# Kernel tuning notes

Measured on AMD Instinct MI355X. Metric: run time of the kernel, lower is better.

Reference implementation:

```python
import math
import jax, jax.numpy as jnp
from jax import lax
import numpy as np

D_MODEL = 2048
BATCH = 1
SEQ = 16384
DEPTH = 2

EPS = 1e-6
D_MIX = D_MODEL
GDN_HEADS = 8
GDN_DK = 128
GDN_DV = 128
GDN_CONV = 4
GDN_CHUNK = 64
MLA_HEADS = 4
MLA_Q_RANK = 448
MLA_KV_RANK = 128
MLA_NOPE = 128
MLA_ROPE = 64
MLA_DV = 128
MLA_BLOCK = 128
ROPE_THETA = 10000.0
SWA_HEADS = 8
SWA_KV_HEADS = 2
SWA_DH = 64
SWA_WINDOW = 128
D_FF = 5632
FFN_CONV = 3

GDN_QK = GDN_HEADS * GDN_DK
GDN_V = GDN_HEADS * GDN_DV
MLA_OUT = MLA_HEADS * MLA_DV
SWA_OUT = SWA_HEADS * SWA_DH
SWA_KV = SWA_KV_HEADS * SWA_DH
IN_SIZES = (GDN_QK, GDN_QK, GDN_V, GDN_V, GDN_HEADS, GDN_HEADS,
            MLA_Q_RANK, MLA_KV_RANK, MLA_ROPE,
            SWA_OUT, SWA_KV, SWA_KV)
D_IN = int(sum(IN_SIZES))
IN_SPLITS = tuple(int(s) for s in np.cumsum(IN_SIZES)[:-1])
N_MOD = 6


def rmsnorm(x, w):
    xf = x.astype(jnp.float32)
    y = xf * lax.rsqrt(jnp.mean(xf * xf, axis=-1, keepdims=True) + EPS)
    return (y * w.astype(jnp.float32)).astype(x.dtype)


def l2norm(x):
    xf = x.astype(jnp.float32)
    return xf * lax.rsqrt(jnp.sum(xf * xf, axis=-1, keepdims=True) + EPS)


def causal_dwconv(x, w):
    K = w.shape[0]
    S = x.shape[1]
    xp = jnp.pad(x, ((0, 0), (K - 1, 0), (0, 0)))
    return sum(xp[:, j:j + S] * w[j] for j in range(K))


def rope(x, positions):
    half = x.shape[-1] // 2
    inv = ROPE_THETA ** (-jnp.arange(half, dtype=jnp.float32) / half)
    ang = positions.astype(jnp.float32)[..., None, None] * inv
    cos, sin = jnp.cos(ang), jnp.sin(ang)
    xf = x.astype(jnp.float32)
    x1, x2 = xf[..., :half], xf[..., half:]
    return jnp.concatenate([x1 * cos - x2 * sin, x2 * cos + x1 * sin], axis=-1).astype(x.dtype)


def alibi_slopes(n):
    return 2.0 ** (-8.0 * (jnp.arange(n, dtype=jnp.float32) + 1.0) / n)


def gated_delta_rule_chunked(q, k, v, g, beta):
    B, S, H, DK = q.shape
    DV = v.shape[-1]
    C = GDN_CHUNK
    N = S // C

    def chunks(t):
        t = t.astype(jnp.float32).reshape((B, N, C, H) + t.shape[3:])
        return jnp.moveaxis(t, 3, 1)

    q = chunks(q) * (DK ** -0.5)
    k = chunks(k)
    v = chunks(v)
    beta = chunks(beta)
    gc = jnp.cumsum(chunks(g), axis=-1)
    incl = jnp.tril(jnp.ones((C, C), bool))
    strict = jnp.tril(jnp.ones((C, C), bool), -1)
    diff = gc[..., :, None] - gc[..., None, :]
    decay = jnp.where(incl, jnp.exp(jnp.where(incl, diff, 0.0)), 0.0)
    k_beta = k * beta[..., None]
    kk = jnp.einsum('bhnid,bhnjd->bhnij', k_beta, k)
    a_mat = jnp.eye(C, dtype=jnp.float32) + jnp.where(strict, kk * decay, 0.0)
    u = lax.linalg.triangular_solve(a_mat, v * beta[..., None], left_side=True, lower=True,
                                    unit_diagonal=True)
    w = lax.linalg.triangular_solve(a_mat, k_beta * jnp.exp(gc)[..., None], left_side=True,
                                    lower=True, unit_diagonal=True)
    qk = jnp.einsum('bhnid,bhnjd->bhnij', q, k) * decay
    q_dec = q * jnp.exp(gc)[..., None]
    k_tail = k * jnp.exp(gc[..., -1:] - gc)[..., None]
    g_tot = jnp.exp(gc[..., -1])
    xs = tuple(jnp.moveaxis(t, 2, 0) for t in (u, w, qk, q_dec, k_tail, g_tot))

    def step(state, inp):
        u_n, w_n, qk_n, qd_n, kt_n, gt_n = inp
        v_new = u_n - jnp.einsum('bhck,bhkv->bhcv', w_n, state)
        o_n = (jnp.einsum('bhck,bhkv->bhcv', qd_n, state)
               + jnp.einsum('bhij,bhjv->bhiv', qk_n, v_new))
        state = state * gt_n[..., None, None] + jnp.einsum('bhck,bhcv->bhkv', kt_n, v_new)
        return state, o_n

    s0 = jnp.zeros((B, H, DK, DV), jnp.float32)
    _, o = lax.scan(step, s0, xs)
    return o.transpose(1, 0, 3, 2, 4).reshape(B, S, H, DV)


def gdn_mixer(q, k, v, z, a, b, conv_w, a_log, dt_bias, norm_w):
    B, S, _ = q.shape
    qkv = jax.nn.silu(causal_dwconv(jnp.concatenate([q, k, v], axis=-1), conv_w))
    q, k, v = jnp.split(qkv, (GDN_QK, 2 * GDN_QK), axis=-1)
    q = l2norm(q.reshape(B, S, GDN_HEADS, GDN_DK))
    k = l2norm(k.reshape(B, S, GDN_HEADS, GDN_DK))
    v = v.reshape(B, S, GDN_HEADS, GDN_DV)
    g = -jnp.exp(a_log.astype(jnp.float32)) * jax.nn.softplus(
        a.astype(jnp.float32) + dt_bias.astype(jnp.float32))
    beta = jax.nn.sigmoid(b.astype(jnp.float32))
    o = gated_delta_rule_chunked(q, k, v, g, beta)
    o = rmsnorm(o, norm_w) * jax.nn.silu(z.astype(jnp.float32).reshape(B, S, GDN_HEADS, GDN_DV))
    return o.reshape(B, S, GDN_V).astype(z.dtype)


def mla_mixer(c_q, c_kv, k_rope_raw, positions, q_norm_w, w_uq, kv_norm_w, w_ukv):
    B, S, _ = c_q.shape
    H = MLA_HEADS
    dqk = MLA_NOPE + MLA_ROPE
    q = (rmsnorm(c_q, q_norm_w) @ w_uq).reshape(B, S, H, dqk)
    q = jnp.concatenate([q[..., :MLA_NOPE], rope(q[..., MLA_NOPE:], positions)], axis=-1)
    q = q * (dqk ** -0.5)
    kv = (rmsnorm(c_kv, kv_norm_w) @ w_ukv).reshape(B, S, H, MLA_NOPE + MLA_DV)
    k_nope, v = kv[..., :MLA_NOPE], kv[..., MLA_NOPE:]
    k_pe = rope(k_rope_raw[:, :, None, :], positions)
    k = jnp.concatenate([k_nope, jnp.broadcast_to(k_pe, (B, S, H, MLA_ROPE))], axis=-1)
    nb = S // MLA_BLOCK
    q_blocks = q.reshape(B, nb, MLA_BLOCK, H, dqk).transpose(1, 0, 2, 3, 4)
    key_idx = jnp.arange(S)

    def block(args):
        qb, n = args
        s = jnp.einsum('bqhd,bkhd->bhqk', qb, k).astype(jnp.float32)
        q_idx = n * MLA_BLOCK + jnp.arange(MLA_BLOCK)
        s = jnp.where(key_idx[None, :] <= q_idx[:, None], s, -jnp.inf)
        p = jax.nn.softmax(s, axis=-1).astype(v.dtype)
        return jnp.einsum('bhqk,bkhd->bqhd', p, v)

    out = lax.map(block, (q_blocks, jnp.arange(nb)))
    return out.transpose(1, 0, 2, 3, 4).reshape(B, S, MLA_OUT)


def swa_mixer(q, k, v, sinks):
    B, S, _ = q.shape
    W = SWA_WINDOW
    nb = S // W
    G = SWA_HEADS // SWA_KV_HEADS
    qb = q.reshape(B, nb, W, SWA_KV_HEADS, G, SWA_DH)
    kb = k.reshape(B, nb, W, SWA_KV_HEADS, SWA_DH)
    vb = v.reshape(B, nb, W, SWA_KV_HEADS, SWA_DH)

    def with_prev(t):
        prev = jnp.concatenate([jnp.zeros_like(t[:, :1]), t[:, :-1]], axis=1)
        return jnp.concatenate([prev, t], axis=2)

    kk, vv = with_prev(kb), with_prev(vb)
    s = jnp.einsum('bnqhgd,bnkhd->bnhgqk', qb, kk).astype(jnp.float32) * (SWA_DH ** -0.5)
    qi = jnp.arange(W)[:, None]
    kj = jnp.arange(2 * W)[None, :]
    dist = (qi + W - kj).astype(jnp.float32)
    key_pos = jnp.arange(nb)[:, None] * W - W + kj
    valid = ((dist >= 0) & (dist < W))[None] & (key_pos >= 0)[:, None, :]
    slopes = alibi_slopes(SWA_HEADS).reshape(SWA_KV_HEADS, G)
    s = s - slopes[:, :, None, None] * dist
    s = jnp.where(valid[None, :, None, None], s, -jnp.inf)
    sink = jnp.broadcast_to(sinks.astype(jnp.float32).reshape(SWA_KV_HEADS, G)[:, :, None, None],
                            s.shape[:-1] + (1,))
    p = jax.nn.softmax(jnp.concatenate([s, sink], axis=-1), axis=-1)[..., :-1]
    o = jnp.einsum('bnhgqk,bnkhd->bnqhgd', p.astype(v.dtype), vv)
    return o.reshape(B, S, SWA_OUT)


def setup_inputs(seed: int = 0) -> dict:
    key = jax.random.key(seed)
    ks = jax.random.split(key, 24)
    f32 = jnp.float32
    L = DEPTH

    def nrm(k, shape, scale):
        return jax.random.normal(k, shape, f32) * scale

    def gain(k, shape):
        return 1.0 + 0.05 * jax.random.normal(k, shape, f32)

    x = nrm(ks[0], (BATCH, SEQ, D_MODEL), 1.0)
    c = nrm(ks[1], (BATCH, D_MODEL), 1.0)
    start = jax.random.randint(ks[2], (BATCH, 1), 0, 1024, jnp.int32)
    positions = start + jnp.arange(SEQ, dtype=jnp.int32)[None, :]
    dt = jnp.exp(jax.random.uniform(ks[11], (L, GDN_HEADS), f32, math.log(1e-3), math.log(1e-1)))
    return {
        'x': x,
        'c': c,
        'positions': positions,
        'ada_w': nrm(ks[3], (L, D_MODEL, N_MOD * D_MODEL), 0.5 * D_MODEL ** -0.5),
        'ada_b': nrm(ks[4], (L, N_MOD * D_MODEL), 0.02),
        'mix_pre_norm': gain(ks[5], (L, D_MODEL)),
        'mix_post_norm': gain(ks[6], (L, D_MODEL)),
        'w_in': nrm(ks[7], (L, D_MODEL, D_IN), D_MODEL ** -0.5),
        'w_out': nrm(ks[8], (L, D_MIX, D_MODEL), D_MIX ** -0.5),
        'gdn_conv': nrm(ks[9], (L, GDN_CONV, 2 * GDN_QK + GDN_V), GDN_CONV ** -0.5),
        'gdn_a_log': jnp.log(jax.random.uniform(ks[10], (L, GDN_HEADS), f32, 1.0, 16.0)),
        'gdn_dt_bias': dt + jnp.log(-jnp.expm1(-dt)),
        'gdn_norm': gain(ks[12], (L, GDN_DV)),
        'mla_q_norm': gain(ks[13], (L, MLA_Q_RANK)),
        'mla_w_uq': nrm(ks[14], (L, MLA_Q_RANK, MLA_HEADS * (MLA_NOPE + MLA_ROPE)), MLA_Q_RANK ** -0.5),
        'mla_kv_norm': gain(ks[15], (L, MLA_KV_RANK)),
        'mla_w_ukv': nrm(ks[16], (L, MLA_KV_RANK, MLA_HEADS * (MLA_NOPE + MLA_DV)), MLA_KV_RANK ** -0.5),
        'swa_sinks': nrm(ks[17], (L, SWA_HEADS), 1.0),
        'ffn_pre_norm': gain(ks[18], (L, D_MODEL)),
        'ffn_post_norm': gain(ks[19], (L, D_MODEL)),
        'ffn_w_up': nrm(ks[20], (L, D_MODEL, 2 * D_FF), D_MODEL ** -0.5),
        'ffn_conv': nrm(ks[21], (L, FFN_CONV, 2 * D_FF), FFN_CONV ** -0.5),
        'ffn_conv_b': nrm(ks[22], (L, 2 * D_FF), 0.02),
        'ffn_w_down': nrm(ks[23], (L, D_FF, D_MODEL), D_FF ** -0.5),
    }


# ... rest of the reference not shown
```

## Files before the change

### kernel.hip

```cpp
#include <hip/hip_runtime.h>
#include <hip/hip_cooperative_groups.h>
#include <cstdio>
#include <cstdint>
namespace cg = cooperative_groups;

#define DI __device__ __forceinline__
typedef unsigned short bf16_t;
typedef short bf16x8 __attribute__((ext_vector_type(8)));
typedef float f32x2 __attribute__((ext_vector_type(2)));
typedef float f32x4 __attribute__((ext_vector_type(4)));
typedef float f32x16 __attribute__((ext_vector_type(16)));
typedef unsigned u32x2 __attribute__((ext_vector_type(2)));
typedef unsigned u32x4 __attribute__((ext_vector_type(4)));
typedef __bf16 bf2_t __attribute__((ext_vector_type(2)));

constexpr int S_ = 16384, D_ = 2048, DINP = 5632, DFF = 5632, DFF2 = 11264;
constexpr int NT = 512;
constexpr float EPS = 1e-6f;
constexpr float LOG2E = 1.4426950408889634f;

constexpr size_t OFF_CTRL = 0;
constexpr size_t OFF_MODP = 4096;
constexpr size_t OFF_XBAR = OFF_MODP + (size_t)2 * 16 * 12288 * 4;
constexpr size_t OFF_W = 2097152;
// ... 349 lines not shown
#pragma unroll
      for (int e = 0; e < 16; ++e) y[e] = 0.f;
#pragma unroll
      for (int j = 0; j < 4; ++j) { const int row = tabs - 3 + j;
        if (row >= 0) { const u32x4 v0 = *(const u32x4*)(proj + (size_t)row * DINP + cb), v1 = *(const u32x4*)(proj + (size_t)row * DINP + cb + 8);
          float xv[16]; unpack8(v0, xv); unpack8(v1, xv + 8); const float* cw = P.gdn_conv + ((size_t)l * 4 + j) * 3072 + cb;
#pragma unroll
          for (int e4 = 0; e4 < 4; ++e4) { const f32x4 wv = *(const f32x4*)(cw + 4 * e4); y[4 * e4] += wv.x * xv[4 * e4]; y[4 * e4 + 1] += wv.y * xv[4 * e4 + 1]; y[4 * e4 + 2] += wv.z * xv[4 * e4 + 2]; y[4 * e4 + 3] += wv.w * xv[4 * e4 + 3]; } } }
#pragma unroll
      for (int e = 0; e < 16; ++e) y[e] = silu_f(y[e]);
      if (X < 2) { float ss = 0.f;
#pragma unroll
        for (int e = 0; e < 16; ++e) ss += y[e] * y[e];
        ss += __shfl_xor(ss, 1); ss += __shfl_xor(ss, 2); ss += __shfl_xor(ss, 4);
        const float rn = rsqrtf(ss + EPS) * (X == 0 ? 0.08838834764831845f : 1.f);
#pragma unroll
        for (int e = 0; e < 16; ++e) y[e] *= rn; }
      if (X == 0) {
        u32x4 p0 = {pack2(y[0], y[1]), pack2(y[2], y[3]), pack2(y[4], y[5]), pack2(y[6], y[7])}, p1 = {pack2(y[8], y[9]), pack2(y[10], y[11]), pack2(y[12], y[13]), pack2(y[14], y[15])};
        *(u32x4*)(qb16 + t * 272 + part * 32) = p0; *(u32x4*)(qb16 + t * 272 + part * 32 + 16) = p1;
#pragma unroll
        for (int b = 0; b < 4; ++b) { u32x2 pk = {pack2(y[4 * b] * egct, y[4 * b + 1] * egct), pack2(y[4 * b + 2] * egct, y[4 * b + 3] * egct)};
          *(u32x2*)(Qd + t * 128 + 32 * (part >> 1) + 8 * b + 4 * (part & 1)) = pk; }
      } else if (X == 1) {
        u32x4 p0 = {pack2(y[0], y[1]), pack2(y[2], y[3]), pack2(y[4], y[5]), pack2(y[6], y[7])}, p1 = {pack2(y[8], y[9]), pack2(y[10], y[11]), pack2(y[12], y[13]), pack2(y[14], y[15])};
        *(u32x4*)(kb16 + t * 272 + part * 32) = p0; *(u32x4*)(kb16 + t * 272 + part * 32 + 16) = p1;
#pragma unroll
        for (int e4 = 0; e4 < 4; ++e4) { f32x4 v = {y[4 * e4], y[4 * e4 + 1], y[4 * e4 + 2], y[4 * e4 + 3]}; *(f32x4*)(kf + t * 128 + part * 16 + 4 * e4) = v; }
#pragma unroll
        for (int e = 0; e < 16; ++e) Kt[(part * 16 + e) * 64 + pjt] = f2bf(y[e] * ktl);
      } else {
#pragma unroll
        for (int e4 = 0; e4 < 4; ++e4) { f32x4 v = {y[4 * e4], y[4 * e4 + 1], y[4 * e4 + 2], y[4 * e4 + 3]}; *(f32x4*)(vf + t * 128 + part * 16 + 4 * e4) = v; }
      }
    }
    { const int cb = C_AZ + hh * 128 + part * 16; const u32x4 v0 = *(const u32x4*)(proj + (size_t)tabs * DINP + cb), v1 = *(const u32x4*)(proj + (size_t)tabs * DINP + cb + 8);
      float zv[16]; unpack8(v0, zv); unpack8(v1, zv + 8);
#pragma unroll
      for (int e = 0; e < 16; ++e) Zt[(part * 16 + e) * 64 + t] = f2bf(silu_f(zv[e])); }
  }
  __syncthreads();
  {
    const int which = w >> 2, ti = (w >> 1) & 1, tj = w & 1; const char* Ab = which ? qb16 : kb16;
    f32x16 acc;
#pragma unroll
    for (int r = 0; r < 16; ++r) acc[r] = 0.f;
#pragma unroll
    for (int s = 0; s < 8; ++s) { const bf16x8 a = *(const bf16x8*)(Ab + (32 * ti + lq) * 272 + (16 * s + 8 * h) * 2), b = *(const bf16x8*)(kb16 + (32 * tj + lq) * 272 + (16 * s + 8 * h) * 2);
      acc = MFMA32(a, b, acc); }
    const int j = 32 * tj + lq; const float gj = gcs[j]; const int pj = 32 * (j >> 5) + perm32(j & 31);
#pragma unroll
    for (int r = 0; r < 16; ++r) { const int i = 32 * ti + crow(r, h); const float dec = __expf(fminf(gcs[i] - gj, 0.f));
      if (which == 0) Lm[i * 64 + j] = (j < i) ? gcs[64 + i] * acc[r] * dec : 0.f;
      else QK[i * 64 + pj] = f2bf((j <= i) ? acc[r] * dec : 0.f); }
  }
  __syncthreads();
  if (tid < 256) {
    const int c = tid; const bool isu = c < 128; const int cc = c & 127;
    const float* rp = (isu ? vf : kf) + cc; const float* sp = gcs + (isu ? 64 : 192);
    float x[64];
#pragma unroll
    for (int i = 0; i < 64; ++i) {
      float r = sp[i] * rp[i * 128];
#pragma unroll
      for (int j = 0; j < i; ++j) r = fmaf(-Lm[i * 64 + j], x[j], r);
      x[i] = r;
    }
    if (isu) {
#pragma unroll
      for (int i8 = 0; i8 < 8; ++i8) { u32x4 v = {pack2(x[8 * i8], x[8 * i8 + 1]), pack2(x[8 * i8 + 2], x[8 * i8 + 3]), pack2(x[8 * i8 + 4], x[8 * i8 + 5]), pack2(x[8 * i8 + 6], x[8 * i8 + 7])}; *(u32x4*)(Ut + cc * 64 + 8 * i8) = v; }
    } else {
      const int pp = 32 * (cc >> 5) + perm32(cc & 31);
#pragma unroll
      for (int i = 0; i < 64; ++i) Wp[i * 128 + pp] = f2bf(x[i]);
    }
  }
  __syncthreads();
}

DI bf16x8 pack_tiles(const f32x4& a, const f32x4& b) { return pack8(a.x, a.y, a.z, a.w, b.x, b.y, b.z, b.w); }
template <int CTRL> DI float dppf(float v) { return __int_as_float(__builtin_amdgcn_update_dpp(0, __float_as_int(v), CTRL, 0xf, 0xf, true)); }
DI float row16_sum(float v) { v += dppf<0xB1>(v); v += dppf<0x4E>(v); v += dppf<0x141>(v); v += dppf<0x140>(v); return v; }
constexpr size_t OFF_SSQP = OFF_GTOT + 8192;
static_assert(OFF_SSQP + (size_t)2 * S_ * 8 * 4 <= OFF_UT, "overlay3");
DI void gdn_scan_item(const Params& P, int l, int hh, int half, char* smem) {
  const int tid = opaque_tid(), lane = tid & 63, w = tid >> 6, l15 = lane & 15, q4 = lane >> 4;
  constexpr int OPB = 62464;
  float* sPart = (float*)(smem + 2 * OPB);
  const size_t hb = (size_t)hh * 256;
  const bf16_t* Wp = (const bf16_t*)(P.ws + OFF_WP) + hb * 8192; const bf16_t* Qd = (const bf16_t*)(P.ws + OFF_QD) + hb * 8192;
  const bf16_t* Kt = (const bf16_t*)(P.ws + OFF_KT) + hb * 8192; const bf16_t* Zt = (const bf16_t*)(P.ws + OFF_ZT) + hb * 8192;
  const bf16_t* QK = (const bf16_t*)(P.ws + OFF_QK) + hb * 4096; const bf16_t* Ut = (const bf16_t*)(P.ws + OFF_UT) + hb * 8192;
  const float* gt = (const float*)(P.ws + OFF_GTOT) + hb;
  float* ssqp = (float*)(P.ws + OFF_SSQP) + (size_t)half * S_ * 8;
  bf16_t* mixin = (bf16_t*)(P.ws + OFF_H);
  if (w >= 4) {
    const int lt = tid - 256;
    const int g256 = (lt >> 4) * 128 + (lt & 15) * 8, l256 = (lt >> 4) * 272 + (lt & 15) * 16;
    const int g128 = (lt >> 3) * 64 + (lt & 7) * 8, l128 = (lt >> 3) * 144 + (lt & 7) * 16;
    u32x4 pw[4], pq[4], pk[4], pqk[2];
#pragma unroll
    for (int i = 0; i < 4; ++i) { pw[i] = *(const u32x4*)(Wp + g256 + i * 2048); pq[i] = *(const u32x4*)(Qd + g256 + i * 2048); pk[i] = *(const u32x4*)(Kt + g128 + i * 2048); }
#pragma unroll
    for (int i = 0; i < 2; ++i) pqk[i] = *(const u32x4*)(QK + g128 + i * 2048);
#pragma unroll
    for (int i = 0; i < 4; ++i) { *(u32x4*)(smem + l256 + i * 4352) = pw[i]; *(u32x4*)(smem + 17408 + l256 + i * 4352) = pq[i]; *(u32x4*)(smem + 34816 + l128 + i * 4608) = pk[i]; }
#pragma unroll
    for (int i = 0; i < 2; ++i) *(u32x4*)(smem + 53248 + l128 + i * 4608) = pqk[i];
#pragma unroll
    for (int i = 0; i < 4; ++i) { pw[i] = *(const u32x4*)(Wp + 8192 + g256 + i * 2048); pq[i] = *(const u32x4*)(Qd + 8192 + g256 + i * 2048); pk[i] = *(const u32x4*)(Kt + 8192 + g128 + i * 2048); }
#pragma unroll
    for (int i = 0; i < 2; ++i) pqk[i] = *(const u32x4*)(QK + 4096 + g128 + i * 2048);
    __syncthreads();
#pragma unroll 1
    for (int n = 0; n < 256; ++n) {
      char* nb = smem + ((n + 1) & 1) * OPB;
      if (n + 1 < 256) {
#pragma unroll
        for (int i = 0; i < 4; ++i) { *(u32x4*)(nb + l256 + i * 4352) = pw[i]; *(u32x4*)(nb + 17408 + l256 + i * 4352) = pq[i]; *(u32x4*)(nb + 34816 + l128 + i * 4608) = pk[i]; }
#pragma unroll
        for (int i = 0; i < 2; ++i) *(u32x4*)(nb + 53248 + l128 + i * 4608) = pqk[i];
      }
      if (n + 2 < 256) { const size_t o8 = (size_t)(n + 2) * 8192, o4 = (size_t)(n + 2) * 4096;
#pragma unroll
        for (int i = 0; i < 4; ++i) { pw[i] = *(const u32x4*)(Wp + o8 + g256 + i * 2048); pq[i] = *(const u32x4*)(Qd + o8 + g256 + i * 2048); pk[i] = *(const u32x4*)(Kt + o8 + g128 + i * 2048); }
#pragma unroll
        for (int i = 0; i < 2; ++i) pqk[i] = *(const u32x4*)(QK + o4 + g128 + i * 2048); }
      __syncthreads();
    }
  } else {
    const int dvc = 64 * half + 16 * w + l15; const float nw = P.gdn_norm[l * 128 + dvc];
    const int uoff = dvc * 64 + 4 * q4;
    f32x4 St[8];
#pragma unroll
    for (int t = 0; t < 8; ++t) St[t] = (f32x4){0.f, 0.f, 0.f, 0.f};
    u32x2 uc[4], un[4], zc[4], zn[4]; float gcur, gn = 0.f;
#pragma unroll
    for (int it = 0; it < 4; ++it) { uc[it] = *(const u32x2*)(Ut + uoff + 16 * it); zc[it] = *(const u32x2*)(Zt + uoff + 16 * it); un[it] = uc[it]; zn[it] = zc[it]; }
    gcur = gt[0];
    __syncthreads();
#pragma unroll 2
    for (int n = 0; n < 256; ++n) {
      const char* cb = smem + (n & 1) * OPB;
      const char* sWp = cb; const char* sQd = cb + 17408; const char* sKt = cb + 34816; const char* sQK = cb + 53248;
      if (n + 1 < 256) { const size_t o8 = (size_t)(n + 1) * 8192;
#pragma unroll
        for (int it = 0; it < 4; ++it) { un[it] = *(const u32x2*)(Ut + o8 + uoff + 16 * it); zn[it] = *(const u32x2*)(Zt + o8 + uoff + 16 * it); }
        gn = gt[n + 1]; }
      bf16x8 sb[4];
#pragma unroll
      for (int ks = 0; ks < 4; ++ks) sb[ks] = pack_tiles(St[2 * ks], St[2 * ks + 1]);
      f32x4 wsv[4], qs[4];
#pragma unroll
      for (int it = 0; it < 4; ++it) { wsv[it] = (f32x4){0.f, 0.f, 0.f, 0.f}; qs[it] = (f32x4){0.f, 0.f, 0.f, 0.f}; }
#pragma unroll
      for (int it = 0; it < 4; ++it)
#pragma unroll
        for (int ks = 0; ks < 4; ++ks) { const int o = (16 * it + l15) * 272 + 64 * ks + 16 * q4;
          const bf16x8 a = *(const bf16x8*)(sWp + o), a2 = *(const bf16x8*)(sQd + o);
          wsv[it] = MFMA16(a, sb[ks], wsv[it]); qs[it] = MFMA16(a2, sb[ks], qs[it]); }
      f32x4 vn[4];
#pragma unroll
      for (int it = 0; it < 4; ++it) { const f32x4 uf = {bflo(uc[it].x), bfhi(uc[it].x), bflo(uc[it].y), bfhi(uc[it].y)}; vn[it] = uf - wsv[it]; }
      bf16x8 vb[2];
#pragma unroll
      for (int ks = 0; ks < 2; ++ks) vb[ks] = pack_tiles(vn[2 * ks], vn[2 * ks + 1]);
#pragma unroll
      for (int it = 0; it < 4; ++it)
#pragma unroll
        for (int ks = 0; ks < 2; ++ks) { const bf16x8 a = *(const bf16x8*)(sQK + (16 * it + l15) * 144 + 64 * ks + 16 * q4); qs[it] = MFMA16(a, vb[ks], qs[it]); }
#pragma unroll
      for (int t = 0; t < 8; ++t) { St[t] *= gcur;
#pragma unroll
        for (int ks = 0; ks < 2; ++ks) { const bf16x8 a = *(const bf16x8*)(sKt + (16 * t + l15) * 144 + 64 * ks + 16 * q4); St[t] = MFMA16(a, vb[ks], St[t]); } }
      float* sp = sPart + (n & 1) * 256;
#pragma unroll
      for (int it = 0; it < 4; ++it) {
        f32x4 ss = qs[it] * qs[it];
        ss.x = row16_sum(ss.x); ss.y = row16_sum(ss.y); ss.z = row16_sum(ss.z); ss.w = row16_sum(ss.w);
        if (l15 == 0) *(f32x4*)(sp + w * 64 + 16 * it + 4 * q4) = ss;
      }
      __syncthreads();
      if (w == 0) ssqp[(size_t)(64 * n + lane) * 8 + hh] = (sp[lane] + sp[64 + lane]) + (sp[128 + lane] + sp[192 + lane]);
#pragma unroll
      for (int it = 0; it < 4; ++it) {
        const float z0 = bflo(zc[it].x), z1 = bfhi(zc[it].x), z2 = bflo(zc[it].y), z3 = bfhi(zc[it].y);
        bf16_t* op = mixin + (size_t)(64 * n + 16 * it + 4 * q4) * 2048 + hh * 128 + dvc;
        op[0] = f2bf(qs[it].x * nw * z0); op[2048] = f2bf(qs[it].y * nw * z1);
        op[4096] = f2bf(qs[it].z * nw * z2); op[6144] = f2bf(qs[it].w * nw * z3);
      }
#pragma unroll
      for (int it = 0; it < 4; ++it) { uc[it] = un[it]; zc[it] = zn[it]; }
      gcur = gn;
    }
  }
  __syncthreads();
}
DI void gdn_fix_phase(const Params& P) {
  const int tid = opaque_tid();
  bf16_t* mixin = (bf16_t*)(P.ws + OFF_H); const float* ssqp = (const float*)(P.ws + OFF_SSQP);
  for (int idx = blockIdx.x * NT + tid; idx < S_ * 128; idx += gridDim.x * NT) {
    const int t = idx >> 7, ck = idx & 127, h = ck >> 4;
    const float r = rsqrtf((ssqp[(size_t)t * 8 + h] + ssqp[(size_t)S_ * 8 + (size_t)t * 8 + h]) * (1.f / 128.f) + EPS);
    u32x4* p = (u32x4*)(mixin + (size_t)t * 2048 + ck * 8); const u32x4 v = *p; float f[8]; unpack8(v, f);
    u32x4 o = {pack2(f[0] * r, f[1] * r), pack2(f[2] * r, f[3] * r), pack2(f[4] * r, f[5] * r), pack2(f[6] * r, f[7] * r)}; *p = o;
  }
}

DI void mla_attn_item(const Params& P, int hd, int b, char* smem) {
  const int tid = opaque_tid(), lane = tid & 63, w = tid >> 6, wq = w & 3, hk = w >> 2, lq = lane & 31, h = lane >> 5;
  const float* qraw = (const float*)(P.ws + OFF_QRAW);
  const bf16_t* Kg = (const bf16_t*)(P.ws + OFF_KMLA) + (size_t)hd * S_ * 192;
  const bf16_t* Vg = (const bf16_t*)(P.ws + OFF_VT) + (size_t)hd * 128 * S_;
  bf16_t* mixin = (bf16_t*)(P.ws + OFF_H);
  const int q = 128 * b + 32 * wq + lq;
  bf16x8 qf[12];
  {
    const float* qp = qraw + (size_t)q * 768 + hd * 192 + 8 * h;
    const float sc = 0.07216878364870322f * LOG2E;
#pragma unroll
    for (int s = 0; s < 8; ++s) { const f32x4 a = *(const f32x4*)(qp + 16 * s), c = *(const f32x4*)(qp + 16 * s + 4);
      qf[s] = pack8(a.x * sc, a.y * sc, a.z * sc, a.w * sc, c.x * sc, c.y * sc, c.z * sc, c.w * sc); }
    const double pq = (double)P.pos[q];
#pragma unroll
    for (int s2 = 0; s2 < 2; ++s2) {
      const f32x4 a0 = *(const f32x4*)(qp + 128 + 16 * s2), a1 = *(const f32x4*)(qp + 128 + 16 * s2 + 4);
      const f32x4 b0 = *(const f32x4*)(qp + 160 + 16 * s2), b1 = *(const f32x4*)(qp + 160 + 16 * s2 + 4);
      float x1[8] = {a0.x, a0.y, a0.z, a0.w, a1.x, a1.y, a1.z, a1.w}, x2[8] = {b0.x, b0.y, b0.z, b0.w, b1.x, b1.y, b1.z, b1.w}, o1[8], o2[8];
#pragma unroll
      for (int j = 0; j < 8; ++j) { double fr = pq * kInvFreq2Pi[16 * s2 + 8 * h + j]; fr -= floor(fr); const float ff = (float)fr;
        const float sn = __builtin_amdgcn_sinf(ff), cs = __builtin_amdgcn_cosf(ff);
        o1[j] = (x1[j] * cs - x2[j] * sn) * sc; o2[j] = (x2[j] * cs + x1[j] * sn) * sc; }
      qf[8 + s2] = pack8(o1[0], o1[1], o1[2], o1[3], o1[4], o1[5], o1[6], o1[7]);
      qf[10 + s2] = pack8(o2[0], o2[1], o2[2], o2[3], o2[4], o2[5], o2[6], o2[7]);
    }
  }
  constexpr int KST = 64 * 400, VST = 128 * 144, STG = KST + VST;
  f32x16 O[4];
#pragma unroll
  for (int i = 0; i < 4; ++i)
#pragma unroll
    for (int r = 0; r < 16; ++r) O[i][r] = 0.f;
  float m_i = -1e30f, l_i = 0.f;
  const int nt = 2 * b + 2;
  u32x4 rk[3], rv[2];
  const int vrow = tid >> 3, vcc = tid & 7;
#pragma unroll
  for (int i = 0; i < 3; ++i) { const int id = tid + NT * i, row = id / 24, cc = id % 24; rk[i] = *(const u32x4*)(Kg + row * 192 + cc * 8); }
#pragma unroll
  for (int i = 0; i < 2; ++i) rv[i] = *(const u32x4*)(Vg + (size_t)(vrow + 64 * i) * S_ + vcc * 8);
#pragma unroll
  for (int i = 0; i < 3; ++i) { const int id = tid + NT * i, row = id / 24, cc = id % 24; *(u32x4*)(smem + row * 400 + cc * 16) = rk[i]; }
#pragma unroll
  for (int i = 0; i < 2; ++i) *(u32x4*)(smem + KST + (vrow + 64 * i) * 144 + vcc * 16) = rv[i];
  __syncthreads();
  for (int kt = 0; kt < nt; ++kt) {
    const char* sK = smem + (kt & 1) * STG; const char* sV = sK + KST;
    const bool more = (kt + 1 < nt);
    if (more) { const size_t ko = (size_t)(kt + 1) * 64 * 192; const int vo = (kt + 1) * 64;
#pragma unroll
      for (int i = 0; i < 3; ++i) { const int id = tid + NT * i, row = id / 24, cc = id % 24; rk[i] = *(const u32x4*)(Kg + ko + row * 192 + cc * 8); }
#pragma unroll
      for (int i = 0; i < 2; ++i) rv[i] = *(const u32x4*)(Vg + (size_t)(vrow + 64 * i) * S_ + vo + vcc * 8); }
    const int key0 = 64 * kt + 32 * hk;
    if (key0 <= 128 * b + 32 * wq) {
      f32x16 st;
#pragma unroll
      for (int r = 0; r < 16; ++r) st[r] = 0.f;
#pragma unroll
      for (int s = 0; s < 12; ++s) { const bf16x8 kf = *(const bf16x8*)(sK + (32 * hk + lq) * 400 + (2 * s + h) * 16); st = MFMA32(kf, qf[s], st); }
      if (key0 + 31 > 128 * b + 32 * wq) {
        int qrel = q - key0 - 4 * h; asm volatile("" : "+v"(qrel));
#pragma unroll
        for (int r = 0; r < 16; ++r) if ((r & 3) + 8 * (r >> 2) > qrel) st[r] = -1e30f;
      }
      float mx = st[0];
#pragma unroll
      for (int r = 1; r < 16; ++r) mx = fmaxf(mx, st[r]);
      mx = fmaxf(mx, __shfl_xor(mx, 32));
      const float m_new = fmaxf(m_i, mx), alpha = exp2f(m_i - m_new);
      float ps = 0.f;
#pragma unroll
      for (int r = 0; r < 16; ++r) { st[r] = exp2f(st[r] - m_new); ps += st[r]; }
      l_i = l_i * alpha + ps; m_i = m_new;
#pragma unroll
      for (int i = 0; i < 4; ++i)
#pragma unroll
        for (int r = 0; r < 16; ++r) O[i][r] *= alpha;
// ... 112 lines not shown
#pragma unroll
    for (int i = 0; i < 2; ++i)
#pragma unroll
      for (int rg = 0; rg < 4; ++rg) { u32x2 pk = {pack2(O[i][4 * rg] * inv, O[i][4 * rg + 1] * inv), pack2(O[i][4 * rg + 2] * inv, O[i][4 * rg + 3] * inv)};
        *(u32x2*)(op + 32 * i + 8 * rg + 4 * h) = pk; }
  }
  __syncthreads();
}

DI float gelu_tanh(float x) { const float y = 0.7978845608028654f * (x + 0.044715f * x * x * x); const float t = 1.f - 2.f / (1.f + __expf(2.f * y)); return 0.5f * x * (1.f + t); }
DI void ffn_act_phase(const Params& P, int l) {
  const int tid = opaque_tid(), lane = tid & 63, w = tid >> 6;
  const bf16_t* u = (const bf16_t*)(P.ws + OFF_BIG); bf16_t* act = (bf16_t*)(P.ws + OFF_ACT);
  const float* cw = P.ffn_conv + (size_t)l * 3 * DFF2; const float* cb = P.ffn_conv_b + (size_t)l * DFF2;
  for (int item = blockIdx.x * 8 + w; item < 512 * 11; item += gridDim.x * 8) {
    const int cbk = item % 11, rr = item / 11; const int ch = cbk * 512 + lane * 8, r0 = rr * 32;
    float wg[3][8], wu[3][8], bg[8], bu[8];
#pragma unroll
    for (int j = 0; j < 3; ++j)
#pragma unroll
      for (int e4 = 0; e4 < 2; ++e4) { const f32x4 a = *(const f32x4*)(cw + (size_t)j * DFF2 + ch + 4 * e4), b = *(const f32x4*)(cw + (size_t)j * DFF2 + DFF + ch + 4 * e4);
        wg[j][4 * e4] = a.x; wg[j][4 * e4 + 1] = a.y; wg[j][4 * e4 + 2] = a.z; wg[j][4 * e4 + 3] = a.w; wu[j][4 * e4] = b.x; wu[j][4 * e4 + 1] = b.y; wu[j][4 * e4 + 2] = b.z; wu[j][4 * e4 + 3] = b.w; }
#pragma unroll
    for (int e4 = 0; e4 < 2; ++e4) { const f32x4 a = *(const f32x4*)(cb + ch + 4 * e4), b = *(const f32x4*)(cb + DFF + ch + 4 * e4);
      bg[4 * e4] = a.x; bg[4 * e4 + 1] = a.y; bg[4 * e4 + 2] = a.z; bg[4 * e4 + 3] = a.w; bu[4 * e4] = b.x; bu[4 * e4 + 1] = b.y; bu[4 * e4 + 2] = b.z; bu[4 * e4 + 3] = b.w; }
    float g2[8], g1[8], u2[8], u1[8];
#pragma unroll
    for (int e = 0; e < 8; ++e) { g2[e] = 0.f; g1[e] = 0.f; u2[e] = 0.f; u1[e] = 0.f; }
    if (r0 >= 2) { unpack8(*(const u32x4*)(u + (size_t)(r0 - 2) * DFF2 + ch), g2); unpack8(*(const u32x4*)(u + (size_t)(r0 - 2) * DFF2 + DFF + ch), u2);
      unpack8(*(const u32x4*)(u + (size_t)(r0 - 1) * DFF2 + ch), g1); unpack8(*(const u32x4*)(u + (size_t)(r0 - 1) * DFF2 + DFF + ch), u1); }
#pragma unroll 1
    for (int rb = 0; rb < 4; ++rb) {
      u32x4 G[8], U[8];
#pragma unroll
      for (int i = 0; i < 8; ++i) { const size_t ro = (size_t)(r0 + rb * 8 + i) * DFF2 + ch; G[i] = *(const u32x4*)(u + ro); U[i] = *(const u32x4*)(u + ro + DFF); }
#pragma unroll
      for (int i = 0; i < 8; ++i) {
        float g0[8], u0[8]; unpack8(G[i], g0); unpack8(U[i], u0);
        float o[8];
#pragma unroll
        for (int e = 0; e < 8; ++e) { const float yg = wg[0][e] * g2[e] + wg[1][e] * g1[e] + wg[2][e] * g0[e] + bg[e]; const float yu = wu[0][e] * u2[e] + wu[1][e] * u1[e] + wu[2][e] * u0[e] + bu[e];
          o[e] = gelu_tanh(yg) * yu; g2[e] = g1[e]; g1[e] = g0[e]; u2[e] = u1[e]; u1[e] = u0[e]; }
        u32x4 pk = {pack2(o[0], o[1]), pack2(o[2], o[3]), pack2(o[4], o[5]), pack2(o[6], o[7])};
        *(u32x4*)(act + (size_t)(r0 + rb * 8 + i) * DFF + ch) = pk;
      }
    }
  }
}

#define XB_TMO      128
#define XB_XCNT(j)  (256  + 64 * (j))
#define XB_XSUB(j)  (1280 + 64 * (j))
#define XB_XGEN(j)  (2304 + 64 * (j))
#define XB_TOP      3328
#define XB_TOPGEN   3392
#define XCD_BAR_WORDS 3456
#define XB_SPIN_CAP (1u << 18)
#define LAS __attribute__((address_space(3)))
DI unsigned xb_ld(unsigned* p)              { return __hip_atomic_load(p, __ATOMIC_RELAXED, __HIP_MEMORY_SCOPE_AGENT); }
DI unsigned xb_add(unsigned* p, unsigned v) { return __hip_atomic_fetch_add(p, v, __ATOMIC_RELAXED, __HIP_MEMORY_SCOPE_AGENT); }
DI unsigned xb_xcc_id() { return (unsigned)__builtin_amdgcn_s_getreg((3 << 11) | 20) & 0xFu; }
#define XB_SPIN(cond, bar) do { unsigned _sp = 0; while (cond) { __builtin_amdgcn_s_sleep(1); \
    if ((++_sp & 255u) == 0u) { if (xb_ld(&(bar)[XB_TMO])) break; if (_sp > XB_SPIN_CAP) { atomicAdd(&(bar)[XB_TMO], 1u); break; } } } } while (0)
struct XcdBarrier { unsigned* bar; unsigned x; volatile LAS unsigned* st; };
DI XcdBarrier xcd_barrier_post(unsigned* bar, volatile LAS unsigned* st) {
  XcdBarrier b; b.bar = bar; b.x = xb_xcc_id(); b.st = st;
  if (threadIdx.x == 0) (void)xb_add(&bar[XB_XCNT(b.x)], 1u);
  return b;
}
DI void xcd_barrier_complete(unsigned* bar, unsigned x, unsigned& nloc, unsigned& nx) {
  const unsigned G = gridDim.x * gridDim.y * gridDim.z;
  unsigned sum, cnt, mine, sp = 0u;
  for (;;) {
    sum = 0u; cnt = 0u; mine = 0u;
#pragma unroll
    for (unsigned j = 0; j < 16; ++j) { const unsigned c = xb_ld(&bar[XB_XCNT(j)]); sum += c; cnt += (c > 0u) ? 1u : 0u; mine = (j == x) ? c : mine; }
    if (sum == G) break;
    __builtin_amdgcn_s_sleep(1);
    if ((++sp & 255u) == 0u) { if (xb_ld(&bar[XB_TMO])) break; if (sp > XB_SPIN_CAP) { atomicAdd(&bar[XB_TMO], 1u); break; } }
  }
  nloc = mine > 0u ? mine : 1u; nx = cnt > 0u ? cnt : 1u;
}
DI void xcd_barrier(char* ws_, char* smem_) {
  XcdBarrier b; b.bar = (unsigned*)(ws_ + OFF_XBAR); b.x = xb_xcc_id(); b.st = (volatile LAS unsigned*)(smem_ + 132112);
  asm volatile("s_waitcnt vmcnt(0)" ::: "memory");
  __syncthreads();
  if (threadIdx.x == 0) {
    unsigned* bar = b.bar;
    __builtin_amdgcn_s_waitcnt(0);
    unsigned nloc = b.st[0], nx = b.st[1];
    if (nloc == 0u) { xcd_barrier_complete(bar, b.x, nloc, nx); b.st[0] = nloc; b.st[1] = nx; }
    const unsigned old = xb_add(&bar[XB_XSUB(b.x)], 1u);
    const unsigned gen = old / nloc;
    if (old + 1u == (gen + 1u) * nloc) {
      __builtin_amdgcn_fence(__ATOMIC_RELEASE, "agent");
      asm volatile("s_waitcnt vmcnt(0)" ::: "memory");
      const unsigned og = xb_add(&bar[XB_TOP], 1u);
      const unsigned tg = og / nx;
      if (og + 1u == (tg + 1u) * nx) xb_add(&bar[XB_TOPGEN], 1u);
      else XB_SPIN(xb_ld(&bar[XB_TOPGEN]) == tg, bar);
      __builtin_amdgcn_fence(__ATOMIC_ACQUIRE, "agent");
      xb_add(&bar[XB_XGEN(b.x)], 1u);
      asm volatile("s_waitcnt vmcnt(0)" ::: "memory");
    } else {
      XB_SPIN(xb_ld(&bar[XB_XGEN(b.x)]) == gen, bar);
      __builtin_amdgcn_fence(__ATOMIC_ACQUIRE, "agent");
      asm volatile("s_waitcnt vmcnt(0)" ::: "memory");
    }
  }
  __syncthreads();
}

__global__ void __launch_bounds__(NT) fwd_megakernel(Params P0) {
  cg::grid_group grid = cg::this_grid();
  __shared__ __attribute__((aligned(16))) char smem[132352];
  const int tid = threadIdx.x;
  char* ws = P0.ws;
  int* ctrl = (int*)(ws + OFF_CTRL);
  if (blockIdx.x == 0 && tid < 64) ctrl[tid] = 0;
  if (blockIdx.x == 0) for (int i = tid; i < XCD_BAR_WORDS; i += NT) ((unsigned*)(ws + OFF_XBAR))[i] = 0u;
  if (tid < 4) ((unsigned*)(smem + 132112))[tid] = 0u;
  if (blockIdx.x == 0 && tid == 0) *(Params*)(ws + OFF_CTRL + 1024) = P0;
  bf16_t* Hb = (bf16_t*)(ws + OFF_H);
  for (int it = blockIdx.x; it < 192 + CV_T5; it += gridDim.x) { if (it < 192) mod_item(P0, it); else convert_item(P0, 0, it - 192, smem); }
  grid.sync();
  (void)xcd_barrier_post((unsigned*)(ws + OFF_XBAR), (volatile LAS unsigned*)(smem + 132112));
  const Params& P = *(const Params*)(ws + OFF_CTRL + 1024);
  rownorm_phase(P, P.x, nullptr, P.out, Hb, 0, 0, nullptr, 0, 1, 0, P.mix_pre, smem);
  xcd_barrier(ws, smem);
  for (int l = 0; l < 2; ++l) {
    { EpiProj epi{(bf16_t*)(ws + OFF_PROJ), (float*)(ws + OFF_AB)}; gemm_phase(Hb, 2048, (const bf16_t*)(ws + OFF_W + W_IN), 2048, 2048, 64, 22, smem, epi); }
    xcd_barrier(ws, smem);
    for (int it = blockIdx.x; it < 448; it += gridDim.x) {
      if (it < 192) mla_q_tile(P, it / 3, it % 3, smem);
      else mla_kv_tile(P, (it - 192) >> 2, (it - 192) & 3, smem);
    }
    for (int id = (blockIdx.x + 64) % gridDim.x; id < 2048; id += gridDim.x) gdn_prep_item(P, l, id >> 3, id & 7, smem);
    xcd_barrier(ws, smem);
    {
      int* sitem = (int*)(smem + 132096);
      for (;;) {
        if (tid == 0) *sitem = atomicAdd(ctrl + 16 * l, 1);
        __syncthreads(); const int item = *sitem; __syncthreads();
        if (item >= 16 + 512 + 256) break;
        if (item < 16) gdn_scan_item(P, l, item >> 1, item & 1, smem);
        else if (item < 528) { const int idx = item - 16; mla_attn_item(P, idx & 3, 127 - (idx >> 2), smem); }
        else { const int idx = item - 528; swa_item(P, l, idx >> 1, idx & 1, smem); }
      }
    }
    xcd_barrier(ws, smem);
    gdn_fix_phase(P);
    xcd_barrier(ws, smem);
    { EpiBf epi{(bf16_t*)(ws + OFF_MIXF), 2048}; gemm_phase(Hb, 2048, (const bf16_t*)(ws + OFF_W + W_OUT), 2048, 2048, 64, 8, smem, epi); }
    xcd_barrier(ws, smem);
    rownorm_phase(P, P.out, (const bf16_t*)(ws + OFF_MIXF), P.out, Hb, l, 2, P.mix_post + l * 2048, l, 4, 3, P.ffn_pre + l * 2048, smem);
    xcd_barrier(ws, smem);
    { EpiBf epi{(bf16_t*)(ws + OFF_BIG), DFF2}; gemm_phase(Hb, 2048, (const bf16_t*)(ws + OFF_W + W_UP), 2048, 2048, 64, 44, smem, epi); }
    xcd_barrier(ws, smem);
    ffn_act_phase(P, l);
    xcd_barrier(ws, smem);
    { EpiBf epi{(bf16_t*)(ws + OFF_Y), 2048}; gemm_phase((const bf16_t*)(ws + OFF_ACT), DFF, (const bf16_t*)(ws + OFF_W + W_DOWN), DFF, DFF, 64, 8, smem, epi); }
    xcd_barrier(ws, smem);
    if (l == 0) {
      for (int it = blockIdx.x; it < CV_T5; it += gridDim.x) convert_item(P, 1, it, smem);
      rownorm_phase(P, P.out, (const bf16_t*)(ws + OFF_Y), P.out, Hb, 0, 5, P.ffn_post, 1, 1, 0, P.mix_pre + 2048, smem);
      xcd_barrier(ws, smem);
    } else {
      rownorm_phase(P, P.out, (const bf16_t*)(ws + OFF_Y), P.out, nullptr, 1, 5, P.ffn_post + 2048, 1, 1, 0, nullptr, smem);
    }
  }
}

extern "C" void kernel_launch(void* const* d_in, const int* in_sizes, int n_in, void* d_out, int out_size, void* d_ws, size_t ws_size, hipStream_t stream) {
  static int grid_blocks = 0;
  if (!grid_blocks) {
    int dev = 0, cus = 0, per = 0;
    (void)hipGetDevice(&dev); (void)hipDeviceGetAttribute(&cus, hipDeviceAttributeMultiprocessorCount, dev);
    (void)hipOccupancyMaxActiveBlocksPerMultiprocessor(&per, fwd_megakernel, NT, 0);
    if (per > 1) per = 1;
    grid_blocks = cus * per; if (grid_blocks <= 0) grid_blocks = 256;
  }
  if (ws_size < OFF_END) { fprintf(stderr, "workspace too small: %zu < %zu\n", ws_size, (size_t)OFF_END); return; }
  Params p{};
  p.x = (const float*)d_in[0]; p.c = (const float*)d_in[1]; p.pos = (const int*)d_in[2];
  p.ada_w = (const float*)d_in[3]; p.ada_b = (const float*)d_in[4]; p.mix_pre = (const float*)d_in[5]; p.mix_post = (const float*)d_in[6];
  p.w_in = (const float*)d_in[7]; p.w_out = (const float*)d_in[8]; p.gdn_conv = (const float*)d_in[9]; p.gdn_a_log = (const float*)d_in[10];
  p.gdn_dt_bias = (const float*)d_in[11]; p.gdn_norm = (const float*)d_in[12]; p.mla_q_norm = (const float*)d_in[13]; p.mla_w_uq = (const float*)d_in[14];
  p.mla_kv_norm = (const float*)d_in[15]; p.mla_w_ukv = (const float*)d_in[16]; p.swa_sinks = (const float*)d_in[17]; p.ffn_pre = (const float*)d_in[18];
  p.ffn_post = (const float*)d_in[19]; p.ffn_w_up = (const float*)d_in[20]; p.ffn_conv = (const float*)d_in[21]; p.ffn_conv_b = (const float*)d_in[22];
  p.ffn_w_down = (const float*)d_in[23];
  p.out = (float*)d_out; p.ws = (char*)d_ws;
  void* args[] = {&p};
  hipError_t e = hipLaunchCooperativeKernel((void*)fwd_megakernel, dim3(grid_blocks), dim3(NT), args, 0, stream);
  if (e != hipSuccess) fprintf(stderr, "cooperative launch failed: %s (grid %d)\n", hipGetErrorString(e), grid_blocks);
}
```

Before: 7.135 ms.

## Offload GDN scan output epilogue to loader warps via shared-memory handoff

The scan warps now write their per-chunk output tile into a double-buffered shared-memory region and go on with the state update. The loader warps, previously idle apart from prefetching, compute the squared-sum partials, apply norm weight and z gating, and store the bf16 output one chunk later. The partial sums are now kept per loader warp (8 partials instead of 2), and the fix phase sums all eight. Shared memory grows by about 25 KB, which may cut occupancy, and the fix phase does more reads.

```diff
diff --git a/kernel.hip b/kernel.hip
--- a/kernel.hip
+++ b/kernel.hip
@@ -455,23 +455,25 @@
 template <int CTRL> DI float dppf(float v) { return __int_as_float(__builtin_amdgcn_update_dpp(0, __float_as_int(v), CTRL, 0xf, 0xf, true)); }
 DI float row16_sum(float v) { v += dppf<0xB1>(v); v += dppf<0x4E>(v); v += dppf<0x141>(v); v += dppf<0x140>(v); return v; }
 constexpr size_t OFF_SSQP = OFF_GTOT + 8192;
-static_assert(OFF_SSQP + (size_t)2 * S_ * 8 * 4 <= OFF_UT, "overlay3");
+static_assert(OFF_SSQP + (size_t)8 * S_ * 8 * 4 <= OFF_UT, "overlay3");
+constexpr int SCAN_OPB = 62464;
+constexpr int SCAN_SO = 2 * SCAN_OPB;
 DI void gdn_scan_item(const Params& P, int l, int hh, int half, char* smem) {
   const int tid = opaque_tid(), lane = tid & 63, w = tid >> 6, l15 = lane & 15, q4 = lane >> 4;
-  constexpr int OPB = 62464;
-  float* sPart = (float*)(smem + 2 * OPB);
   const size_t hb = (size_t)hh * 256;
   const bf16_t* Wp = (const bf16_t*)(P.ws + OFF_WP) + hb * 8192; const bf16_t* Qd = (const bf16_t*)(P.ws + OFF_QD) + hb * 8192;
   const bf16_t* Kt = (const bf16_t*)(P.ws + OFF_KT) + hb * 8192; const bf16_t* Zt = (const bf16_t*)(P.ws + OFF_ZT) + hb * 8192;
   const bf16_t* QK = (const bf16_t*)(P.ws + OFF_QK) + hb * 4096; const bf16_t* Ut = (const bf16_t*)(P.ws + OFF_UT) + hb * 8192;
   const float* gt = (const float*)(P.ws + OFF_GTOT) + hb;
-  float* ssqp = (float*)(P.ws + OFF_SSQP) + (size_t)half * S_ * 8;
   bf16_t* mixin = (bf16_t*)(P.ws + OFF_H);
   if (w >= 4) {
-    const int lt = tid - 256;
+    const int lt = tid - 256, wl = w - 4;
+    const int dvc = 64 * half + 16 * wl + l15; const float nw = P.gdn_norm[l * 128 + dvc];
+    const int uoff = dvc * 64 + 4 * q4;
+    float* ssqp = (float*)(P.ws + OFF_SSQP) + (size_t)(half * 4 + wl) * S_ * 8;
     const int g256 = (lt >> 4) * 128 + (lt & 15) * 8, l256 = (lt >> 4) * 272 + (lt & 15) * 16;
     const int g128 = (lt >> 3) * 64 + (lt & 7) * 8, l128 = (lt >> 3) * 144 + (lt & 7) * 16;
-    u32x4 pw[4], pq[4], pk[4], pqk[2];
+    u32x4 pw[4], pq[4], pk[4], pqk[2]; u32x2 zc[4], zn[4];
 #pragma unroll
     for (int i = 0; i < 4; ++i) { pw[i] = *(const u32x4*)(Wp + g256 + i * 2048); pq[i] = *(const u32x4*)(Qd + g256 + i * 2048); pk[i] = *(const u32x4*)(Kt + g128 + i * 2048); }
 #pragma unroll
@@ -484,41 +486,63 @@
     for (int i = 0; i < 4; ++i) { pw[i] = *(const u32x4*)(Wp + 8192 + g256 + i * 2048); pq[i] = *(const u32x4*)(Qd + 8192 + g256 + i * 2048); pk[i] = *(const u32x4*)(Kt + 8192 + g128 + i * 2048); }
 #pragma unroll
     for (int i = 0; i < 2; ++i) pqk[i] = *(const u32x4*)(QK + 4096 + g128 + i * 2048);
+#pragma unroll
+    for (int it = 0; it < 4; ++it) { zc[it] = (u32x2){0u, 0u}; zn[it] = zc[it]; }
     __syncthreads();
 #pragma unroll 1
-    for (int n = 0; n < 256; ++n) {
-      char* nb = smem + ((n + 1) & 1) * OPB;
-      if (n + 1 < 256) {
-#pragma unroll
-        for (int i = 0; i < 4; ++i) { *(u32x4*)(nb + l256 + i * 4352) = pw[i]; *(u32x4*)(nb + 17408 + l256 + i * 4352) = pq[i]; *(u32x4*)(nb + 34816 + l128 + i * 4608) = pk[i]; }
-#pragma unroll
-        for (int i = 0; i < 2; ++i) *(u32x4*)(nb + 53248 + l128 + i * 4608) = pqk[i];
+    for (int n = 0; n <= 256; ++n) {
+      if (n < 256) {
+        char* nb = smem + ((n + 1) & 1) * SCAN_OPB;
+        if (n + 1 < 256) {
+#pragma unroll
+          for (int i = 0; i < 4; ++i) { *(u32x4*)(nb + l256 + i * 4352) = pw[i]; *(u32x4*)(nb + 17408 + l256 + i * 4352) = pq[i]; *(u32x4*)(nb + 34816 + l128 + i * 4608) = pk[i]; }
+#pragma unroll
+          for (int i = 0; i < 2; ++i) *(u32x4*)(nb + 53248 + l128 + i * 4608) = pqk[i];
+        }
+        if (n + 2 < 256) { const size_t o8 = (size_t)(n + 2) * 8192, o4 = (size_t)(n + 2) * 4096;
+#pragma unroll
+          for (int i = 0; i < 4; ++i) { pw[i] = *(const u32x4*)(Wp + o8 + g256 + i * 2048); pq[i] = *(const u32x4*)(Qd + o8 + g256 + i * 2048); pk[i] = *(const u32x4*)(Kt + o8 + g128 + i * 2048); }
+#pragma unroll
+          for (int i = 0; i < 2; ++i) pqk[i] = *(const u32x4*)(QK + o4 + g128 + i * 2048); }
+#pragma unroll
+        for (int it = 0; it < 4; ++it) zn[it] = *(const u32x2*)(Zt + (size_t)n * 8192 + uoff + 16 * it);
       }
-      if (n + 2 < 256) { const size_t o8 = (size_t)(n + 2) * 8192, o4 = (size_t)(n + 2) * 4096;
-#pragma unroll
-        for (int i = 0; i < 4; ++i) { pw[i] = *(const u32x4*)(Wp + o8 + g256 + i * 2048); pq[i] = *(const u32x4*)(Qd + o8 + g256 + i * 2048); pk[i] = *(const u32x4*)(Kt + o8 + g128 + i * 2048); }
-#pragma unroll
-        for (int i = 0; i < 2; ++i) pqk[i] = *(const u32x4*)(QK + o4 + g128 + i * 2048); }
-      __syncthreads();
+      if (n >= 1) {
+        const int m = n - 1; const char* so = smem + SCAN_SO + (m & 1) * 16384 + (wl * 4) * 1024 + lane * 16;
+#pragma unroll
+        for (int it = 0; it < 4; ++it) {
+          const f32x4 o = *(const f32x4*)(so + it * 1024);
+          f32x4 ss = o * o;
+          ss.x = row16_sum(ss.x); ss.y = row16_sum(ss.y); ss.z = row16_sum(ss.z); ss.w = row16_sum(ss.w);
+          const int row = 64 * m + 16 * it + 4 * q4;
+          if (l15 == 0) { float* sp = ssqp + (size_t)row * 8 + hh; sp[0] = ss.x; sp[8] = ss.y; sp[16] = ss.z; sp[24] = ss.w; }
+          const float z0 = bflo(zc[it].x), z1 = bfhi(zc[it].x), z2 = bflo(zc[it].y), z3 = bfhi(zc[it].y);
+          bf16_t* op = mixin + (size_t)row * 2048 + hh * 128 + dvc;
+          op[0] = f2bf(o.x * nw * z0); op[2048] = f2bf(o.y * nw * z1); op[4096] = f2bf(o.z * nw * z2); op[6144] = f2bf(o.w * nw * z3);
+        }
+      }
+#pragma unroll
+      for (int it = 0; it < 4; ++it) zc[it] = zn[it];
+      if (n < 256) __syncthreads();
     }
   } else {
-    const int dvc = 64 * half + 16 * w + l15; const float nw = P.gdn_norm[l * 128 + dvc];
+    const int dvc = 64 * half + 16 * w + l15;
     const int uoff = dvc * 64 + 4 * q4;
     f32x4 St[8];
 #pragma unroll
     for (int t = 0; t < 8; ++t) St[t] = (f32x4){0.f, 0.f, 0.f, 0.f};
-    u32x2 uc[4], un[4], zc[4], zn[4]; float gcur, gn = 0.f;
-#pragma unroll
-    for (int it = 0; it < 4; ++it) { uc[it] = *(const u32x2*)(Ut + uoff + 16 * it); zc[it] = *(const u32x2*)(Zt + uoff + 16 * it); un[it] = uc[it]; zn[it] = zc[it]; }
+    u32x2 uc[4], un[4]; float gcur, gn = 0.f;
+#pragma unroll
+    for (int it = 0; it < 4; ++it) { uc[it] = *(const u32x2*)(Ut + uoff + 16 * it); un[it] = uc[it]; }
     gcur = gt[0];
     __syncthreads();
 #pragma unroll 2
     for (int n = 0; n < 256; ++n) {
-      const char* cb = smem + (n & 1) * OPB;
+      const char* cb = smem + (n & 1) * SCAN_OPB;
       const char* sWp = cb; const char* sQd = cb + 17408; const char* sKt = cb + 34816; const char* sQK = cb + 53248;
       if (n + 1 < 256) { const size_t o8 = (size_t)(n + 1) * 8192;
 #pragma unroll
-        for (int it = 0; it < 4; ++it) { un[it] = *(const u32x2*)(Ut + o8 + uoff + 16 * it); zn[it] = *(const u32x2*)(Zt + o8 + uoff + 16 * it); }
+        for (int it = 0; it < 4; ++it) un[it] = *(const u32x2*)(Ut + o8 + uoff + 16 * it);
         gn = gt[n + 1]; }
       bf16x8 sb[4];
 #pragma unroll
@@ -542,29 +566,17 @@
       for (int it = 0; it < 4; ++it)
 #pragma unroll
         for (int ks = 0; ks < 2; ++ks) { const bf16x8 a = *(const bf16x8*)(sQK + (16 * it + l15) * 144 + 64 * ks + 16 * q4); qs[it] = MFMA16(a, vb[ks], qs[it]); }
+      { char* so = smem + SCAN_SO + (n & 1) * 16384 + (w * 4) * 1024 + lane * 16;
+#pragma unroll
+        for (int it = 0; it < 4; ++it) *(f32x4*)(so + it * 1024) = qs[it]; }
 #pragma unroll
       for (int t = 0; t < 8; ++t) { St[t] *= gcur;
 #pragma unroll
         for (int ks = 0; ks < 2; ++ks) { const bf16x8 a = *(const bf16x8*)(sKt + (16 * t + l15) * 144 + 64 * ks + 16 * q4); St[t] = MFMA16(a, vb[ks], St[t]); } }
-      float* sp = sPart + (n & 1) * 256;
-#pragma unroll
-      for (int it = 0; it < 4; ++it) {
-        f32x4 ss = qs[it] * qs[it];
-        ss.x = row16_sum(ss.x); ss.y = row16_sum(ss.y); ss.z = row16_sum(ss.z); ss.w = row16_sum(ss.w);
-        if (l15 == 0) *(f32x4*)(sp + w * 64 + 16 * it + 4 * q4) = ss;
-      }
+#pragma unroll
+      for (int it = 0; it < 4; ++it) uc[it] = un[it];
+      gcur = gn;
       __syncthreads();
-      if (w == 0) ssqp[(size_t)(64 * n + lane) * 8 + hh] = (sp[lane] + sp[64 + lane]) + (sp[128 + lane] + sp[192 + lane]);
-#pragma unroll
-      for (int it = 0; it < 4; ++it) {
-        const float z0 = bflo(zc[it].x), z1 = bfhi(zc[it].x), z2 = bflo(zc[it].y), z3 = bfhi(zc[it].y);
-        bf16_t* op = mixin + (size_t)(64 * n + 16 * it + 4 * q4) * 2048 + hh * 128 + dvc;
-        op[0] = f2bf(qs[it].x * nw * z0); op[2048] = f2bf(qs[it].y * nw * z1);
-        op[4096] = f2bf(qs[it].z * nw * z2); op[6144] = f2bf(qs[it].w * nw * z3);
-      }
-#pragma unroll
-      for (int it = 0; it < 4; ++it) { uc[it] = un[it]; zc[it] = zn[it]; }
-      gcur = gn;
     }
   }
   __syncthreads();
@@ -574,9 +586,12 @@
   bf16_t* mixin = (bf16_t*)(P.ws + OFF_H); const float* ssqp = (const float*)(P.ws + OFF_SSQP);
   for (int idx = blockIdx.x * NT + tid; idx < S_ * 128; idx += gridDim.x * NT) {
     const int t = idx >> 7, ck = idx & 127, h = ck >> 4;
-    const float r = rsqrtf((ssqp[(size_t)t * 8 + h] + ssqp[(size_t)S_ * 8 + (size_t)t * 8 + h]) * (1.f / 128.f) + EPS);
-    u32x4* p = (u32x4*)(mixin + (size_t)t * 2048 + ck * 8); const u32x4 v = *p; float f[8]; unpack8(v, f);
-    u32x4 o = {pack2(f[0] * r, f[1] * r), pack2(f[2] * r, f[3] * r), pack2(f[4] * r, f[5] * r), pack2(f[6] * r, f[7] * r)}; *p = o;
+    float sq = 0.f;
+#pragma unroll
+    for (int p = 0; p < 8; ++p) sq += ssqp[((size_t)p * S_ + t) * 8 + h];
+    const float r = rsqrtf(sq * (1.f / 128.f) + EPS);
+    u32x4* pp = (u32x4*)(mixin + (size_t)t * 2048 + ck * 8); const u32x4 v = *pp; float f[8]; unpack8(v, f);
+    u32x4 o = {pack2(f[0] * r, f[1] * r), pack2(f[2] * r, f[3] * r), pack2(f[4] * r, f[5] * r), pack2(f[6] * r, f[7] * r)}; *pp = o;
   }
 }
 
@@ -855,7 +870,7 @@
   nloc = mine > 0u ? mine : 1u; nx = cnt > 0u ? cnt : 1u;
 }
 DI void xcd_barrier(char* ws_, char* smem_) {
-  XcdBarrier b; b.bar = (unsigned*)(ws_ + OFF_XBAR); b.x = xb_xcc_id(); b.st = (volatile LAS unsigned*)(smem_ + 132112);
+  XcdBarrier b; b.bar = (unsigned*)(ws_ + OFF_XBAR); b.x = xb_xcc_id(); b.st = (volatile LAS unsigned*)(smem_ + 157712);
   asm volatile("s_waitcnt vmcnt(0)" ::: "memory");
   __syncthreads();
   if (threadIdx.x == 0) {
@@ -886,18 +901,18 @@
 
 __global__ void __launch_bounds__(NT) fwd_megakernel(Params P0) {
   cg::grid_group grid = cg::this_grid();
-  __shared__ __attribute__((aligned(16))) char smem[132352];
+  __shared__ __attribute__((aligned(16))) char smem[157952];
   const int tid = threadIdx.x;
   char* ws = P0.ws;
   int* ctrl = (int*)(ws + OFF_CTRL);
   if (blockIdx.x == 0 && tid < 64) ctrl[tid] = 0;
   if (blockIdx.x == 0) for (int i = tid; i < XCD_BAR_WORDS; i += NT) ((unsigned*)(ws + OFF_XBAR))[i] = 0u;
-  if (tid < 4) ((unsigned*)(smem + 132112))[tid] = 0u;
+  if (tid < 4) ((unsigned*)(smem + 157712))[tid] = 0u;
   if (blockIdx.x == 0 && tid == 0) *(Params*)(ws + OFF_CTRL + 1024) = P0;
   bf16_t* Hb = (bf16_t*)(ws + OFF_H);
   for (int it = blockIdx.x; it < 192 + CV_T5; it += gridDim.x) { if (it < 192) mod_item(P0, it); else convert_item(P0, 0, it - 192, smem); }
   grid.sync();
-  (void)xcd_barrier_post((unsigned*)(ws + OFF_XBAR), (volatile LAS unsigned*)(smem + 132112));
+  (void)xcd_barrier_post((unsigned*)(ws + OFF_XBAR), (volatile LAS unsigned*)(smem + 157712));
   const Params& P = *(const Params*)(ws + OFF_CTRL + 1024);
   rownorm_phase(P, P.x, nullptr, P.out, Hb, 0, 0, nullptr, 0, 1, 0, P.mix_pre, smem);
   xcd_barrier(ws, smem);
@@ -911,7 +926,7 @@
     for (int id = (blockIdx.x + 64) % gridDim.x; id < 2048; id += gridDim.x) gdn_prep_item(P, l, id >> 3, id & 7, smem);
     xcd_barrier(ws, smem);
     {
-      int* sitem = (int*)(smem + 132096);
+      int* sitem = (int*)(smem + 157696);
       for (;;) {
         if (tid == 0) *sitem = atomicAdd(ctrl + 16 * l, 1);
         __syncthreads(); const int item = *sitem; __syncthreads();
```

Result: faster. 6.882 ms (-3.5%).
